# Performance work log

Measured on AMD Instinct MI355X. Metric: run time of the kernel, lower is better.

The kernel has to match this reference:

```python
"""One inference step of a hybrid decoder trunk (1 layer) for a prompt group and a sample group
sharing the same weights.

Layer (pre-RMSNorm, plain residual adds):
  xn = RMSNorm(h)
  z  = xn @ w_in  (single combined projection; columns partitioned among head groups)
      [ q (8x128) | k (8x128) | v (8x128) | g (1024) | u (1024) | vg (1024) ]
  retention head group (8 heads): rotary q/k, multi-scale decay gamma_h = 1 - 2^(-5-h),
      chunkwise-recurrent form (chunk 128), per-head RMS group norm, swish(g) gate -> 1024 ch
  chunk spatial-gating head group (8 groups x 128 ch): u*(W_s[g] vn + b[g]) inside 128-aligned chunks,
      W_s masked lower-triangular (diagonal included), vn = LayerNorm(gelu(vg)) -> 1024 ch
  h = h + concat(ret, gmlp) @ w_o
  ConvFFN: a = RMSNorm(h) @ w_up (2*D_FF), causal depthwise conv width 3 over positions,
      split -> silu(gate) * up -> @ w_down ; h = h + ffn
  per-layer embedding: h = h + (p[i] @ w_ple_proj) * sigmoid(RMSNorm(h) @ w_ple_gate)
Final RMSNorm.

Inputs:
  x_prompt (BATCH, SEQ, D_MODEL), x_sample (DEC_BATCH, DEC_SEQ, D_MODEL)
  p_prompt (DEPTH, BATCH, SEQ, 256), p_sample (DEPTH, DEC_BATCH, DEC_SEQ, 256)
  state_ret  (DEPTH, DEC_BATCH, RET_HEADS, RET_DK, RET_DV)  retention recurrent matrix state
  state_conv (DEPTH, DEC_BATCH, CONV_W-1, 2*D_FF)          last 2 up-projected rows of the ConvFFN
  weights with leading DEPTH axis, g_final (D_MODEL,)
Outputs (tuple):
  y_prompt          (BATCH, SEQ, D_MODEL)
  y_sample          (DEC_BATCH, DEC_SEQ, D_MODEL)
  ret_state_prompt  (DEPTH, BATCH, RET_HEADS, RET_DK, RET_DV)
  conv_state_prompt (DEPTH, BATCH, CONV_W-1, 2*D_FF)
  ret_state_sample  (DEPTH, DEC_BATCH, RET_HEADS, RET_DK, RET_DV)
  conv_state_sample (DEPTH, DEC_BATCH, CONV_W-1, 2*D_FF)
  gm_v_sample       (DEPTH, DEC_BATCH, DEC_SEQ, GM_WIDTH)  normalised v rows of the new chunk
"""
import math
import jax, jax.numpy as jnp
from jax import lax

D_MODEL = 2048
BATCH = 4
SEQ = 2048
DEPTH = 1
DEC_BATCH = 128
DEC_SEQ = 1
PAST_LEN = 16384

RET_HEADS = 8
RET_DK = 128
RET_DV = 128
RET_QK = RET_HEADS * RET_DK
RET_WIDTH = RET_HEADS * RET_DV
RET_CHUNK = 128
GM_GROUPS = 8
GM_GROUP_DIM = 128
GM_WIDTH = GM_GROUPS * GM_GROUP_DIM
GM_CHUNK = 128
MIX_WIDTH = RET_WIDTH + GM_WIDTH
IN_COLS = 2 * RET_QK + 2 * RET_WIDTH + 2 * GM_WIDTH
D_FF = 5632
CONV_W = 3
PLE_DIM = 256
ROPE_THETA = 10000.0
EPS = 1e-6


_SPLITS = [RET_QK, 2 * RET_QK, 2 * RET_QK + RET_WIDTH, 2 * RET_QK + 2 * RET_WIDTH,
           2 * RET_QK + 2 * RET_WIDTH + GM_WIDTH]


def _rmsnorm(x, g):
    x32 = x.astype(jnp.float32)
    y = x32 * lax.rsqrt(jnp.mean(x32 * x32, axis=-1, keepdims=True) + EPS)
    return (y * g.astype(jnp.float32)).astype(x.dtype)


def _layernorm(x, g, b):
    x32 = x.astype(jnp.float32)
    mu = jnp.mean(x32, axis=-1, keepdims=True)
    xc = x32 - mu
    y = xc * lax.rsqrt(jnp.mean(xc * xc, axis=-1, keepdims=True) + EPS)
    return (y * g.astype(jnp.float32) + b.astype(jnp.float32)).astype(x.dtype)


def _rope(x, pos):
    dh = x.shape[-1]
    half = dh // 2
    inv = ROPE_THETA ** (-jnp.arange(0, dh, 2, dtype=jnp.float32) / dh)
    ang = pos.astype(jnp.float32)[:, None] * inv[None, :]
    cos = jnp.cos(ang)[None, :, None, :]
    sin = jnp.sin(ang)[None, :, None, :]
    x1, x2 = x[..., :half], x[..., half:]
    return jnp.concatenate([x1 * cos - x2 * sin, x2 * cos + x1 * sin], axis=-1)


def _ret_chunk_len(L):
    if L % RET_CHUNK == 0:
        return RET_CHUNK
    if L < RET_CHUNK:
        return L
    return math.gcd(L, RET_CHUNK)


def _retention(q, k, v, S0):
    """Chunkwise-recurrent retention, exactly equal to S_t = gamma S_{t-1} + k_t v_t^T, o_t = q_t S_t.
    q, k: (B, L, H, DK) f32; v: (B, L, H, DV) f32; S0: (B, H, DK, DV) f32."""
    B, L, H, _ = q.shape
    c = _ret_chunk_len(L)
    n = L // c
    log_g = jnp.log1p(-jnp.exp2(-5.0 - jnp.arange(H, dtype=jnp.float32)))
    idx = jnp.arange(c, dtype=jnp.float32)
    diff = idx[:, None] - idx[None, :]
    dmask = jnp.where(diff >= 0, jnp.exp(log_g[:, None, None] * jnp.maximum(diff, 0.0)), 0.0)
    q_dec = jnp.exp(log_g[:, None] * (idx + 1.0))[..., None]
    k_dec = jnp.exp(log_g[:, None] * (c - 1.0 - idx))[..., None]
    c_dec = jnp.exp(log_g * c)[:, None, None]

    def to_chunks(t):
        return t.reshape(B, n, c, H, t.shape[-1]).transpose(1, 0, 3, 2, 4)

    def step(S, xs):
        qc, kc, vc = xs
        sc = jnp.einsum('bhid,bhjd->bhij', qc, kc) * dmask
        o = (jnp.einsum('bhij,bhje->bhie', sc, vc)
             + jnp.einsum('bhid,bhde->bhie', qc * q_dec, S))
        S = S * c_dec + jnp.einsum('bhjd,bhje->bhde', kc * k_dec, vc)
        return S, o

    S, o = lax.scan(step, S0, (to_chunks(q), to_chunks(k), to_chunks(v)))
    o = o.transpose(1, 0, 3, 2, 4).reshape(B, L, H, -1)
    return o, S


def _chunk_spatial(vn, ws, bs):
    """Per-group causal position mixing inside 128-aligned chunks.
    vn: (B, L, GM_WIDTH); ws: (G, C, C); bs: (G, C). Position within chunk = t mod C."""
    B, L, C = vn.shape
    c = L if L <= GM_CHUNK else GM_CHUNK
    Lp = -(-L // c) * c
    if Lp != L:
        vn = jnp.pad(vn, ((0, 0), (0, Lp - L), (0, 0)))
    n = Lp // c
    vr = vn.reshape(B, n, c, GM_GROUPS, GM_GROUP_DIM)
    mask = jnp.tril(jnp.ones((c, c), dtype=bool))
    wm = jnp.where(mask[None], ws[:, :c, :c], 0.0).astype(vn.dtype)
    out = jnp.einsum('gts,bnsgd->bntgd', wm, vr) + bs[:, :c].T.astype(vn.dtype)[None, None, :, :, None]
    return out.reshape(B, Lp, C)[:, :L]


def _layer(h, p, pos, S0, conv_buf, g_attn, w_in, gm_ln_g, gm_ln_b, gm_ws, gm_bs, w_o,
           g_ffn, w_up, conv_w, conv_b, w_down, g_ple, w_ple_gate, w_ple_proj):
    B, L, _ = h.shape
    dt = h.dtype
    xn = _rmsnorm(h, g_attn)
    z = xn @ w_in
    q, k, v, g, u, vg = jnp.split(z, _SPLITS, axis=-1)
    q = _rope(q.reshape(B, L, RET_HEADS, RET_DK).astype(jnp.float32), pos)
    k = _rope(k.reshape(B, L, RET_HEADS, RET_DK).astype(jnp.float32), pos) * (RET_DK ** -0.5)
    v = v.reshape(B, L, RET_HEADS, RET_DV).astype(jnp.float32)
    o, S_new = _retention(q, k, v, S0.astype(jnp.float32))
    o = o * lax.rsqrt(jnp.mean(o * o, axis=-1, keepdims=True) + EPS)
    ret_out = o.reshape(B, L, RET_WIDTH).astype(dt) * jax.nn.silu(g)
    u = jax.nn.gelu(u)
    vn = _layernorm(jax.nn.gelu(vg), gm_ln_g, gm_ln_b)
    gm_out = u * _chunk_spatial(vn, gm_ws, gm_bs)
    h = h + jnp.concatenate([ret_out, gm_out], axis=-1) @ w_o
    a = _rmsnorm(h, g_ffn) @ w_up
    a_ext = jnp.concatenate([conv_buf.astype(dt), a], axis=1)
    ac = (a_ext[:, 0:L] * conv_w[0] + a_ext[:, 1:L + 1] * conv_w[1]
          + a_ext[:, 2:L + 2] * conv_w[2] + conv_b)
    gate, up = jnp.split(ac, 2, axis=-1)
    h = h + (jax.nn.silu(gate) * up) @ w_down
    conv_new = a_ext[:, -(CONV_W - 1):]
    h = h + (p.astype(dt) @ w_ple_proj) * jax.nn.sigmoid(_rmsnorm(h, g_ple) @ w_ple_gate)
    return h, S_new, conv_new, vn


def setup_inputs(seed: int = 0) -> dict:
    key = jax.random.key(seed)
    ks = jax.random.split(key, 24)
    f32 = jnp.float32
    nrm = lambda k, shp, s: jax.random.normal(k, shp, f32) * s
    return {
        "x_prompt": nrm(ks[0], (BATCH, SEQ, D_MODEL), 1.0),
        "x_sample": nrm(ks[1], (DEC_BATCH, DEC_SEQ, D_MODEL), 1.0),
        "p_prompt": nrm(ks[2], (DEPTH, BATCH, SEQ, PLE_DIM), 1.0),
        "p_sample": nrm(ks[3], (DEPTH, DEC_BATCH, DEC_SEQ, PLE_DIM), 1.0),
        "state_ret": nrm(ks[4], (DEPTH, DEC_BATCH, RET_HEADS, RET_DK, RET_DV), 0.3),
        "state_conv": nrm(ks[5], (DEPTH, DEC_BATCH, CONV_W - 1, 2 * D_FF), 1.0),
        "g_attn": 1.0 + nrm(ks[6], (DEPTH, D_MODEL), 0.02),
        "w_in": nrm(ks[7], (DEPTH, D_MODEL, IN_COLS), D_MODEL ** -0.5),
        "gm_ln_g": 1.0 + nrm(ks[8], (DEPTH, GM_WIDTH), 0.02),
        "gm_ln_b": nrm(ks[9], (DEPTH, GM_WIDTH), 0.02),
        "gm_ws": nrm(ks[10], (DEPTH, GM_GROUPS, GM_CHUNK, GM_CHUNK), GM_CHUNK ** -0.5),
        "gm_bs": 1.0 + nrm(ks[11], (DEPTH, GM_GROUPS, GM_CHUNK), 0.02),
        "w_o": nrm(ks[12], (DEPTH, MIX_WIDTH, D_MODEL), MIX_WIDTH ** -0.5),
        "g_ffn": 1.0 + nrm(ks[13], (DEPTH, D_MODEL), 0.02),
        "w_up": nrm(ks[14], (DEPTH, D_MODEL, 2 * D_FF), D_MODEL ** -0.5),
        "conv_w": nrm(ks[15], (DEPTH, CONV_W, 2 * D_FF), CONV_W ** -0.5),
        "conv_b": nrm(ks[16], (DEPTH, 2 * D_FF), 0.02),
        "w_down": nrm(ks[17], (DEPTH, D_FF, D_MODEL), D_FF ** -0.5),
        "g_ple": 1.0 + nrm(ks[18], (DEPTH, D_MODEL), 0.02),
        "w_ple_gate": nrm(ks[19], (DEPTH, D_MODEL, D_MODEL), D_MODEL ** -0.5),
        "w_ple_proj": nrm(ks[20], (DEPTH, PLE_DIM, D_MODEL), PLE_DIM ** -0.5),
        "g_final": 1.0 + nrm(ks[21], (D_MODEL,), 0.02),
    }


def reference(x_prompt, x_sample, p_prompt, p_sample, state_ret, state_conv,
              g_attn, w_in, gm_ln_g, gm_ln_b, gm_ws, gm_bs, w_o, g_ffn, w_up, conv_w, conv_b,
              w_down, g_ple, w_ple_gate, w_ple_proj, g_final):
    Bp, Lp, _ = x_prompt.shape
    Bs, Ls, _ = x_sample.shape
    pos_p = jnp.arange(Lp, dtype=jnp.int32)
    pos_s = PAST_LEN + jnp.arange(Ls, dtype=jnp.int32)
    hp, hs = x_prompt, x_sample
    ret_p, conv_p, ret_s, conv_s, gmv_s = [], [], [], [], []
    for i in range(DEPTH):
        w = (g_attn[i], w_in[i], gm_ln_g[i], gm_ln_b[i], gm_ws[i], gm_bs[i], w_o[i],
             g_ffn[i], w_up[i], conv_w[i], conv_b[i], w_down[i], g_ple[i], w_ple_gate[i], w_ple_proj[i])
        S0p = jnp.zeros((Bp, RET_HEADS, RET_DK, RET_DV), jnp.float32)
        cb0p = jnp.zeros((Bp, CONV_W - 1, 2 * D_FF), x_prompt.dtype)
        hp, Sp, cp, _ = _layer(hp, p_prompt[i], pos_p, S0p, cb0p, *w)
        hs, Ss, cs, vs = _layer(hs, p_sample[i], pos_s, state_ret[i], state_conv[i], *w)
        ret_p.append(Sp.astype(state_ret.dtype))
        conv_p.append(cp.astype(state_conv.dtype))
        ret_s.append(Ss.astype(state_ret.dtype))
        conv_s.append(cs.astype(state_conv.dtype))
        gmv_s.append(vs)
    y_prompt = _rmsnorm(hp, g_final)
    y_sample = _rmsnorm(hs, g_final)
    return (y_prompt, y_sample, jnp.stack(ret_p), jnp.stack(conv_p),
            jnp.stack(ret_s), jnp.stack(conv_s), jnp.stack(gmv_s))
```

## Files before the change

### kernel.hip

```cpp
#include <hip/hip_runtime.h>
#include <hip/hip_cooperative_groups.h>
#include <cstdio>
#include <cstdint>
#include <cmath>
namespace cg = cooperative_groups;

#ifndef MK_N_LAUNCHES
#define MK_N_LAUNCHES 1
#endif

namespace pg8 {
#define PG8_LAS __attribute__((address_space(3)))
typedef unsigned short bf16_t;
typedef short bf16x8 __attribute__((ext_vector_type(8)));
typedef float f32x4 __attribute__((ext_vector_type(4)));
typedef unsigned u32x4 __attribute__((ext_vector_type(4)));
constexpr int BM = 256, BK = 64, HALF = 128, HTB = HALF * BK * 2  , STAGE_BYTES = 8 * HTB, NXCD = 8, WGM = 8;

__host__ __device__ __forceinline__ int lds_byte(int r, int c) { const int st = (r >> 4) * 2 + (c >> 5), rr = r & 15, cc = c & 31, ob = rr * 64 + cc * 2; return st * 1024 + (ob ^ (((ob >> 9) & 1) << 5)); }
__host__ __device__ __forceinline__ void stage_rc(int b, int& R, int& C) { const int st = b / 1024, sb = b % 1024, swz = sb ^ (((sb >> 9) & 1) << 5); R = (st >> 1) * 16 + swz / 64; C = (st & 1) * 32 + (swz % 64) / 2; }
__host__ __device__ __forceinline__ int perm32(int rho) { const int n = rho >> 4, i = rho & 15; return 8 * (i >> 2) + 4 * n + (i & 3); }

struct Unit { int pm, pn; };
struct Gemm { const bf16_t* A; const bf16_t* Bt; int M, N, K; };
// ... 170 lines not shown
__device__ __forceinline__ void xcd_barrier_complete(unsigned* bar, unsigned x, unsigned& nloc, unsigned& nx) {
    const unsigned G = gridDim.x * gridDim.y * gridDim.z;
    unsigned sum, cnt, mine, sp = 0u;
    for (;;) {
        sum = 0u; cnt = 0u; mine = 0u;
#pragma unroll
        for (unsigned j = 0; j < 16; ++j) { const unsigned c = xb_ld(&bar[XB_XCNT(j)]); sum += c; cnt += (c > 0u) ? 1u : 0u; mine = (j == x) ? c : mine; }
        if (sum == G) break;
        __builtin_amdgcn_s_sleep(1);
        if ((++sp & 255u) == 0u) { if (xb_ld(&bar[XB_TMO])) break; if (sp > XB_SPIN_CAP) { atomicAdd(&bar[XB_TMO], 1u); break; } }
    }
    nloc = mine > 0u ? mine : 1u; nx = cnt > 0u ? cnt : 1u;
}

__device__ __forceinline__ void xcd_barrier(const XcdBarrier& b) {
    asm volatile("s_waitcnt vmcnt(0)" ::: "memory");
    __syncthreads();
    if (threadIdx.x == 0) {
        unsigned* bar = b.bar;
        __builtin_amdgcn_s_waitcnt(0);
        unsigned nloc = b.st[0], nx = b.st[1];
        if (nloc == 0u) { xcd_barrier_complete(bar, b.x, nloc, nx); b.st[0] = nloc; b.st[1] = nx; }
        const unsigned old = xb_add(&bar[XB_XSUB(b.x)], 1u);
        const unsigned gen = old / nloc;
        if (old + 1u == (gen + 1u) * nloc) {
            __builtin_amdgcn_fence(__ATOMIC_RELEASE, "agent");
            asm volatile("s_waitcnt vmcnt(0)" ::: "memory");
            const unsigned og = xb_add(&bar[XB_TOP], 1u);
            const unsigned tg = og / nx;
            if (og + 1u == (tg + 1u) * nx) xb_add(&bar[XB_TOPGEN], 1u);
            else XB_SPIN(xb_ld(&bar[XB_TOPGEN]) == tg, bar);
            __builtin_amdgcn_fence(__ATOMIC_ACQUIRE, "agent");
            xb_add(&bar[XB_XGEN(b.x)], 1u);
            asm volatile("s_waitcnt vmcnt(0)" ::: "memory");
        } else {
            XB_SPIN(xb_ld(&bar[XB_XGEN(b.x)]) == gen, bar);
            __builtin_amdgcn_fence(__ATOMIC_ACQUIRE, "agent");
            asm volatile("s_waitcnt vmcnt(0)" ::: "memory");
        }
    }
    __syncthreads();
}

constexpr int MP = 8192, MS = 128, MT = MP + MS, D = 2048, NIN = 6144, NUP = 11264, DFF = 5632, PLE = 256, SEQ = 2048, NH = 8;
constexpr float EPS = 1e-6f;
constexpr int NPHASE = 10;
constexpr size_t MiB = 1u << 20;
constexpr size_t WS_BAR = 0, BAR_BYTES = 16384;
constexpr size_t WS_SS1 = 64 * 1024, WS_SS2 = 128 * 1024, WS_SS3 = 192 * 1024, WS_STATS = 256 * 1024;
constexpr size_t WS_RINV = 384 * 1024;
constexpr size_t WS_ROPE = 1 * MiB, WS_ROPES = 2 * MiB;
constexpr size_t WS_WIN = 4 * MiB, WS_WO = 28 * MiB, WS_WUP = 36 * MiB, WS_WDN = 80 * MiB, WS_WG = 102 * MiB, WS_WP = 110 * MiB;
constexpr size_t WS_AB = 112 * MiB, WS_PB = 145 * MiB, WS_MIX = 150 * MiB, WS_Z = 183 * MiB, WS_ACT = 183 * MiB, WS_KV = 281 * MiB, WS_PP = 281 * MiB;
constexpr size_t WS_RAW = 313 * MiB, WS_AS = 335 * MiB, WS_END = 346 * MiB;
static_assert(WS_AB + (size_t)MT * D * 2 <= WS_PB && WS_PB + (size_t)MT * PLE * 2 <= WS_MIX && WS_MIX + (size_t)MT * D * 2 <= WS_Z, "ws map 1");
static_assert(WS_Z + (size_t)MT * NIN * 2 <= WS_KV && WS_ACT + (size_t)MT * DFF * 2 <= WS_KV && WS_KV + (size_t)512 * 16384 * 4 <= WS_RAW, "ws map 2");
static_assert(WS_RAW + (size_t)128 * 4 * NUP * 4 <= WS_AS && WS_AS + (size_t)MS * NUP * 4 <= WS_END && WS_PP + (size_t)MT * D * 4 <= WS_END, "ws map 3");
constexpr size_t O_RETP = 17039360, O_CONVP = 17563648, O_RETS = 17653760, O_CONVS = 34430976, O_GMV = 37314560, O_END = 37445632;
constexpr int LDS_BYTES = 147456, MISC_OFF = LDS_BYTES - 256;
constexpr int LDP = 136;
constexpr int TILE_B = 128 * LDP * 2;

struct Params { const float* in[22]; float* out; unsigned char* ws; float log2g[8]; float invf[64]; int ph_lo, ph_hi, use_cg, pad; };

#define LDS_WAIT() asm volatile("s_waitcnt lgkmcnt(0)" ::: "memory")
__device__ __forceinline__ float lo16(unsigned u) { return __uint_as_float(u << 16); }
__device__ __forceinline__ float hi16(unsigned u) { return __uint_as_float(u & 0xffff0000u); }
__device__ __forceinline__ float bf2f(bf16 b) { return __uint_as_float((unsigned)b << 16); }
__device__ __forceinline__ unsigned pk2(float lo, float hi) { return pg8::cvt_pk_bf16(lo, hi); }
__device__ __forceinline__ bf16 f2bf(float f) { return (bf16)(pg8::cvt_pk_bf16(f, 0.f) & 0xffffu); }
__device__ __forceinline__ float sigmoid_(float x) { return __builtin_amdgcn_rcpf(1.0f + __builtin_amdgcn_exp2f(-1.44269504089f * x)); }
__device__ __forceinline__ float silu_(float x) { return x * sigmoid_(x); }
__device__ __forceinline__ float gelu_(float x) { return x * sigmoid_(1.5957691216f * (x + 0.044715f * x * x * x)); }
__device__ __forceinline__ float wave_sum(float v) {
#pragma unroll
    for (int o = 1; o < 64; o <<= 1) v += __shfl_xor(v, o);
    return v;
}
__device__ __forceinline__ void atomic_addf(float* p, float v) { (void)__hip_atomic_fetch_add(p, v, __ATOMIC_RELAXED, __HIP_MEMORY_SCOPE_AGENT); }
template <int CTRL> __device__ __forceinline__ float dppf(float x) { return __int_as_float(__builtin_amdgcn_mov_dpp(__float_as_int(x), CTRL, 0xf, 0xf, false)); }

using pg8::Unit;
struct EpiZ {
    static constexpr bool PERM = true, AFTER_DRAIN = false;
    bf16* Z;
    __device__ __forceinline__ void operator()(const f32x4 (&acc)[2][2][4][2], const Unit& u, int wr, int wc, int fr, int fq) const {
        const int row0 = u.pm * 256 + wr * 64 + fr, col0 = u.pn * 256 + wc * 32 + 8 * fq;
        const int mode = u.pn < 12 ? 0 : (u.pn < 16 ? 1 : 2);
#pragma unroll
        for (int ai = 0; ai < 2; ++ai)
#pragma unroll
            for (int m = 0; m < 4; ++m) { bf16* rowp = Z + (size_t)(row0 + ai * 128 + m * 16) * NIN + col0;
#pragma unroll
                for (int bj = 0; bj < 2; ++bj) { f32x4 v0 = acc[ai][bj][m][0], v1 = acc[ai][bj][m][1];
                    if (mode == 1) {
#pragma unroll
                        for (int j = 0; j < 4; ++j) { v0[j] = silu_(v0[j]); v1[j] = silu_(v1[j]); } }
                    else if (mode == 2) {
#pragma unroll
                        for (int j = 0; j < 4; ++j) { v0[j] = gelu_(v0[j]); v1[j] = gelu_(v1[j]); } }
                    v4u w; w.x = pk2(v0[0], v0[1]); w.y = pk2(v0[2], v0[3]); w.z = pk2(v1[0], v1[1]); w.w = pk2(v1[2], v1[3]);
                    *(v4u*)(rowp + bj * 128) = w; } }
    }
};
template <int BASE_BF16> struct EpiRes {
    const float* rowscale;
    static constexpr bool PERM = true, AFTER_DRAIN = false;
    const float* base; bf16* hb; float* ss;
    __device__ __forceinline__ void operator()(const f32x4 (&acc)[2][2][4][2], const Unit& u, int wr, int wc, int fr, int fq) const {
        const int row0 = u.pm * 256 + wr * 64 + fr, col0 = u.pn * 256 + wc * 32 + 8 * fq;
// ... 24 lines not shown
            for (int ai = 0; ai < 2; ++ai)
#pragma unroll
                for (int m = 0; m < 4; ++m) atomic_addf(ss + row0 + ai * 128 + m * 16, sacc[ai][m]); }
    }
};
struct EpiPP {
    static constexpr bool PERM = true, AFTER_DRAIN = false;
    bf16* pp;
    __device__ __forceinline__ void operator()(const f32x4 (&acc)[2][2][4][2], const Unit& u, int wr, int wc, int fr, int fq) const {
        const int row0 = u.pm * 256 + wr * 64 + fr, col0 = u.pn * 256 + wc * 32 + 8 * fq;
#pragma unroll
        for (int ai = 0; ai < 2; ++ai)
#pragma unroll
            for (int m = 0; m < 4; ++m) { if (row0 + ai * 128 + m * 16 >= MT) continue; bf16* rowp = pp + (size_t)(row0 + ai * 128 + m * 16) * D + col0;
#pragma unroll
                for (int bj = 0; bj < 2; ++bj) { const f32x4 v0 = acc[ai][bj][m][0], v1 = acc[ai][bj][m][1]; v4u w; w.x = pk2(v0[0], v0[1]); w.y = pk2(v0[2], v0[3]); w.z = pk2(v1[0], v1[1]); w.w = pk2(v1[2], v1[3]); *(v4u*)(rowp + bj * 128) = w; } }
    }
};
struct EpiGate {
    static constexpr bool PERM = true, AFTER_DRAIN = false;
    const bf16* pp; const bf16* hb; float* h; const float* ss2; float* ss3;
    __device__ __forceinline__ void operator()(const f32x4 (&acc)[2][2][4][2], const Unit& u, int wr, int wc, int fr, int fq) const {
        const int row0 = u.pm * 256 + wr * 64 + fr, col0 = u.pn * 256 + wc * 32 + 8 * fq;
        float sacc[2][4];
#pragma unroll
        for (int ai = 0; ai < 2; ++ai) {
            v4u hw[4][2], pw[4][2]; float r2[4];
#pragma unroll
            for (int m = 0; m < 4; ++m) { const int row = row0 + ai * 128 + m * 16; r2[m] = ss2[row];
#pragma unroll
                for (int bj = 0; bj < 2; ++bj) { hw[m][bj] = *(const v4u*)(hb + (size_t)row * D + col0 + bj * 128); pw[m][bj] = *(const v4u*)(pp + (size_t)row * D + col0 + bj * 128); } }
#pragma unroll
            for (int m = 0; m < 4; ++m) { const size_t off = (size_t)(row0 + ai * 128 + m * 16) * D + col0; float s = 0.f;
                const float rr = __builtin_amdgcn_rsqf(r2[m] * (1.0f / D) + EPS);
#pragma unroll
                for (int bj = 0; bj < 2; ++bj) { const v4u h4 = hw[m][bj], p4 = pw[m][bj];
                    const f32x4 hv0 = {lo16(h4.x), hi16(h4.x), lo16(h4.y), hi16(h4.y)}, hv1 = {lo16(h4.z), hi16(h4.z), lo16(h4.w), hi16(h4.w)};
                    const f32x4 pv0 = {lo16(p4.x), hi16(p4.x), lo16(p4.y), hi16(p4.y)}, pv1 = {lo16(p4.z), hi16(p4.z), lo16(p4.w), hi16(p4.w)};
                    const f32x4 a0 = acc[ai][bj][m][0], a1 = acc[ai][bj][m][1]; f32x4 o0, o1;
#pragma unroll
                    for (int j = 0; j < 4; ++j) { o0[j] = hv0[j] + pv0[j] * sigmoid_(rr * a0[j]); o1[j] = hv1[j] + pv1[j] * sigmoid_(rr * a1[j]); }
                    *(f32x4*)(h + off + bj * 128) = o0; *(f32x4*)(h + off + bj * 128 + 4) = o1;
                    s += ((o0[0] * o0[0] + o0[1] * o0[1]) + (o0[2] * o0[2] + o0[3] * o0[3])) + ((o1[0] * o1[0] + o1[1] * o1[1]) + (o1[2] * o1[2] + o1[3] * o1[3])); }
                s += __shfl_xor(s, 16); s += __shfl_xor(s, 32); sacc[ai][m] = s; }
            asm volatile("" ::: "memory"); }
        if (fq == 0) {
#pragma unroll
            for (int ai = 0; ai < 2; ++ai)
#pragma unroll
                for (int m = 0; m < 4; ++m) atomic_addf(ss3 + row0 + ai * 128 + m * 16, sacc[ai][m]); }
    }
};
struct EpiUp {
    static constexpr bool PERM = false, AFTER_DRAIN = false;
    bf16* act; float* raw; const float* ss1; const float* cw; const float* cb; LAS float* wl;
    __device__ __forceinline__ void operator()(const f32x4 (&acc)[2][2][4][2], const Unit& u, int wr, int wc, int fr, int fq) const {
        const int row0 = u.pm * 256 + wr * 64 + fr;
        LAS float* wb = wl + (wr * 4 + wc) * 256;
        { const int l = fq * 16 + fr, v = l >> 3, c4 = l & 7;
          const float* src = ((v & 3) == 3 ? cb : cw + (v & 3) * NUP) + (v >> 2) * DFF + u.pn * 128 + wc * 32 + 4 * c4;
          *(LAS f32x4*)(wb + v * 32 + 4 * c4) = *(const f32x4*)src; }
        float rs[2][4];
#pragma unroll
        for (int ai = 0; ai < 2; ++ai)
#pragma unroll
            for (int m = 0; m < 4; ++m) rs[ai][m] = __builtin_amdgcn_rsqf(ss1[row0 + ai * 128 + m * 16] * (1.0f / D) + EPS);
#pragma unroll
        for (int n = 0; n < 2; ++n) {
            const int cg_ = u.pn * 128 + wc * 32 + 16 * n + 4 * fq;
            const volatile LAS f32x4* wv = (const volatile LAS f32x4*)(wb + 16 * n + 4 * fq);
#pragma unroll
            for (int ai = 0; ai < 2; ++ai) {
                f32x4 l1g = {0.f, 0.f, 0.f, 0.f}, l2g = l1g, l1u = l1g, l2u = l1g;
#pragma unroll
                for (int m = 0; m < 4; ++m) {
                    const int row = row0 + ai * 128 + m * 16;
                    f32x4 sg;
                    { const f32x4 g = acc[ai][0][m][n] * rs[ai][m];
                      if (m == 0 && fr < 2) *(f32x4*)(raw + ((size_t)(row >> 6) * 4 + 2 + fr) * NUP + cg_) = g;
                      if (m == 3 && fr >= 14) *(f32x4*)(raw + ((size_t)(row >> 6) * 4 + (fr - 14)) * NUP + cg_) = g;
                      f32x4 r1, r2, x1, x2;
#pragma unroll
                      for (int j = 0; j < 4; ++j) { r1[j] = dppf<0x121>(g[j]); r2[j] = dppf<0x122>(g[j]); }
#pragma unroll
                      for (int j = 0; j < 4; ++j) { x1[j] = fr == 0 ? l1g[j] : r1[j]; x2[j] = fr < 2 ? l2g[j] : r2[j]; }
                      l1g = r1; l2g = r2;
                      const f32x4 w0 = wv[0], w1 = wv[8], w2 = wv[16], bb = wv[24];
                      const f32x4 ag = w0 * x2 + w1 * x1 + w2 * g + bb;
#pragma unroll
                      for (int j = 0; j < 4; ++j) sg[j] = silu_(ag[j]);
                      asm volatile("" : "+v"(sg)); }
                    f32x4 o;
                    { const f32x4 up = acc[ai][1][m][n] * rs[ai][m];
                      if (m == 0 && fr < 2) *(f32x4*)(raw + ((size_t)(row >> 6) * 4 + 2 + fr) * NUP + DFF + cg_) = up;
                      if (m == 3 && fr >= 14) *(f32x4*)(raw + ((size_t)(row >> 6) * 4 + (fr - 14)) * NUP + DFF + cg_) = up;
                      f32x4 r1, r2, x1, x2;
#pragma unroll
                      for (int j = 0; j < 4; ++j) { r1[j] = dppf<0x121>(up[j]); r2[j] = dppf<0x122>(up[j]); }
#pragma unroll
                      for (int j = 0; j < 4; ++j) { x1[j] = fr == 0 ? l1u[j] : r1[j]; x2[j] = fr < 2 ? l2u[j] : r2[j]; }
                      l1u = r1; l2u = r2;
                      const f32x4 w0 = wv[32], w1 = wv[40], w2 = wv[48], bb = wv[56];
                      o = (w0 * x2 + w1 * x1 + w2 * up + bb) * sg; }
                    v2u w; w.x = pk2(o[0], o[1]); w.y = pk2(o[2], o[3]);
                    *(v2u*)(act + (size_t)row * DFF + cg_) = w; } } }
    }
};

struct EpiAS {
    static constexpr bool PERM = false, AFTER_DRAIN = false;
    float* as; const float* ss1;
    __device__ __forceinline__ void operator()(const f32x4 (&acc)[2][2][4][2], const Unit& u, int wr, int wc, int fr, int fq) const {
#pragma unroll
        for (int m = 0; m < 4; ++m) { const int s_ = wr * 64 + m * 16 + fr; const float r = __builtin_amdgcn_rsqf(ss1[MP + s_] * (1.0f / D) + EPS);
#pragma unroll
            for (int n = 0; n < 2; ++n) { const int cg_ = u.pn * 128 + wc * 32 + 16 * n + 4 * fq;
                *(f32x4*)(as + (size_t)s_ * NUP + cg_) = acc[0][0][m][n] * r; *(f32x4*)(as + (size_t)s_ * NUP + DFF + cg_) = acc[0][1][m][n] * r; } }
    }
};
struct SampleOrder {
    int idx;
    __device__ __forceinline__ bool next(int i, Unit& u) const { if (i != 0 || idx < 0) return false; u.pm = MP / 256; u.pn = idx; return true; }
    __device__ __forceinline__ void a_ready(const Unit&) const {}
    __device__ __forceinline__ void done(const Unit&) const {}
};

struct ProjOrder {
    int first, nw;
    __device__ __forceinline__ bool next(int i, Unit& u) const { if (first < 0) return false; const int j = first + i * nw; if (j >= (MP / 256 + 1) * (D / 256)) return false; u.pm = j >> 3; u.pn = j & 7; return true; }
    __device__ __forceinline__ void a_ready(const Unit&) const {}
    __device__ __forceinline__ void done(const Unit&) const {}
};
template <int RT, int NK>
__device__ __forceinline__ void skinny_batch(f32x4 (&acc)[RT][2], const bf16* ap, const bf16* bp, int K) {
    bf16x8 bq[NK][2], aq[NK][RT];
#pragma unroll
    for (int kk = 0; kk < NK; ++kk) { bq[kk][0] = *(const bf16x8*)(bp + 32 * kk); bq[kk][1] = *(const bf16x8*)(bp + (size_t)16 * K + 32 * kk);
#pragma unroll
        for (int rt = 0; rt < RT; ++rt) aq[kk][rt] = *(const bf16x8*)(ap + (size_t)rt * 16 * K + 32 * kk); }
#pragma unroll
    for (int kk = 0; kk < NK; ++kk)
#pragma unroll
        for (int rt = 0; rt < RT; ++rt) { acc[rt][0] = __builtin_amdgcn_mfma_f32_16x16x32_bf16(bq[kk][0], aq[kk][rt], acc[rt][0], 0, 0, 0); acc[rt][1] = __builtin_amdgcn_mfma_f32_16x16x32_bf16(bq[kk][1], aq[kk][rt], acc[rt][1], 0, 0, 0); }
}
template <int RT, class F>
__device__ __forceinline__ void skinny_gemm(LAS unsigned char* lds, const bf16* A, const bf16* Bt, int N, int K, int u0, int ustride, const F& f) {
    const int tid = threadIdx.x, lane = tid & 63, w = tid >> 6, fr = lane & 15, fq = lane >> 4;
    constexpr int nrb = 8 / RT, ROWS = 16 * RT;
    const int nunits = nrb * (N / 32), kw = K / 8;
    LAS float* red = (LAS float*)lds;
    for (int u = u0; u < nunits; u += ustride) {
        const int rb = u % nrb, cb = u / nrb, row0 = rb * ROWS, col0 = cb * 32;
        f32x4 acc[RT][2];
#pragma unroll
        for (int rt = 0; rt < RT; ++rt) { acc[rt][0] = (f32x4){0.f, 0.f, 0.f, 0.f}; acc[rt][1] = (f32x4){0.f, 0.f, 0.f, 0.f}; }
        const bf16* ap = A + (size_t)(row0 + fr) * K + w * kw + 8 * fq;
        const bf16* bp = Bt + (size_t)(col0 + fr) * K + w * kw + 8 * fq;
        if constexpr (RT <= 2) {
            int k = 0;
            if (kw == 704) { skinny_batch<RT, 11>(acc, ap, bp, K); skinny_batch<RT, 11>(acc, ap + 352, bp + 352, K); k = 704; }
            for (; k + 256 <= kw; k += 256) skinny_batch<RT, 8>(acc, ap + k, bp + k, K);
            for (; k < kw; k += 32) skinny_batch<RT, 1>(acc, ap + k, bp + k, K);
        } else {
#pragma unroll 2
        for (int k = 0; k < kw; k += 32) {
            const bf16x8 b0 = *(const bf16x8*)(bp + k), b1 = *(const bf16x8*)(bp + (size_t)16 * K + k);
#pragma unroll
            for (int rt = 0; rt < RT; ++rt) { const bf16x8 av = *(const bf16x8*)(ap + (size_t)rt * 16 * K + k);
                acc[rt][0] = __builtin_amdgcn_mfma_f32_16x16x32_bf16(b0, av, acc[rt][0], 0, 0, 0);
                acc[rt][1] = __builtin_amdgcn_mfma_f32_16x16x32_bf16(b1, av, acc[rt][1], 0, 0, 0); }
        }
        }
#pragma unroll
        for (int rt = 0; rt < RT; ++rt)
#pragma unroll
            for (int ct = 0; ct < 2; ++ct) *(LAS f32x4*)(red + (w * ROWS + 16 * rt + fr) * 32 + 16 * ct + 4 * fq) = acc[rt][ct];
        __syncthreads();
#pragma unroll
        for (int it = 0; it < RT; ++it) { const int e = tid + 512 * it, r = e >> 5, c = e & 31; float v = 0.f;
#pragma unroll
            for (int ww = 0; ww < 8; ++ww) v += red[(ww * ROWS + r) * 32 + c];
            f(row0 + r, col0 + c, v); }
        __syncthreads();
    }
// ... 138 lines not shown
__device__ __forceinline__ void mm128_tt(f32x4 (&acc)[8], const LAS bf16* At, const LAS bf16* Bn, int wave, int lane) {
#pragma unroll
    for (int ks = 0; ks < 4; ++ks) {
        const bf16x8 a = tr_frag(At, wave, ks, lane);
#pragma unroll
        for (int ct = 0; ct < 8; ++ct) acc[ct] = __builtin_amdgcn_mfma_f32_16x16x32_bf16(tr_frag(Bn, ct, ks, lane), a, acc[ct], 0, 0, 0);
    }
}
__device__ __forceinline__ void tile_commit_N(LAS bf16* dst, const TileX& t, int tid) {
#pragma unroll
    for (int it = 0; it < 4; ++it) { const int idx = tid + 512 * it, j = idx >> 4, c8 = idx & 15; *(LAS v4u*)(dst + j * LDP + 8 * c8) = t.x[it]; }
}

__global__ void __launch_bounds__(512, 2) mk_fwd(Params a) {
    extern __shared__ __attribute__((aligned(16))) unsigned char lds_raw[];
    LAS unsigned char* lds = (LAS unsigned char*)lds_raw;
    const int tid = threadIdx.x, lane = tid & 63, wave = __builtin_amdgcn_readfirstlane(tid >> 6), fr = lane & 15, fq = lane >> 4;
    const int G = gridDim.x, blk = blockIdx.x;
    const int gw = blk * 8 + wave, NGW = G * 8;
    const int gt = blk * 512 + tid, NGT = G * 512;
    unsigned char* ws = a.ws;
#define x_p (a.in[0])
#define x_s (a.in[1])
#define p_p (a.in[2])
#define p_s (a.in[3])
#define state_ret (a.in[4])
#define state_conv (a.in[5])
#define gm_ln_g (a.in[8])
#define gm_ln_b (a.in[9])
#define gm_ws (a.in[10])
#define gm_bs (a.in[11])
#define conv_w (a.in[15])
#define conv_b (a.in[16])
#define g_final (a.in[21])
#define out (a.out)
#define SS1 ((float*)(ws + WS_SS1))
#define SS2 ((float*)(ws + WS_SS2))
#define SS3 ((float*)(ws + WS_SS3))
#define STATS ((float*)(ws + WS_STATS))
#define ROPE ((float*)(ws + WS_ROPE))
#define ROPES ((float*)(ws + WS_ROPES))
#define Win_t ((bf16*)(ws + WS_WIN))
#define Wo_t ((bf16*)(ws + WS_WO))
#define Wup_t ((bf16*)(ws + WS_WUP))
#define Wdn_t ((bf16*)(ws + WS_WDN))
#define Wg_t ((bf16*)(ws + WS_WG))
#define Wp_t ((bf16*)(ws + WS_WP))
#define AB ((bf16*)(ws + WS_AB))
#define PB ((bf16*)(ws + WS_PB))
#define MIX ((bf16*)(ws + WS_MIX))
#define Z ((bf16*)(ws + WS_Z))
#define ACT ((bf16*)(ws + WS_ACT))
#define KV ((float*)(ws + WS_KV))
#define PP ((bf16*)(ws + WS_MIX))
#define RAW ((float*)(ws + WS_RAW))
#define AS ((float*)(ws + WS_AS))

    volatile LAS unsigned* MISC = (volatile LAS unsigned*)(lds + MISC_OFF);
    if (tid < 64) MISC[tid] = 0u;
    __syncthreads();
    XcdBarrier bar; bar.bar = (unsigned*)(ws + WS_BAR); bar.x = 0; bar.st = nullptr;
    if (MK_N_LAUNCHES == 1) bar = xcd_barrier_post((unsigned*)(ws + WS_BAR), MISC + 8);
    const int lo = a.ph_lo, hi = a.ph_hi;
#ifndef PHMASK
#define PHMASK 0xffff
#endif
#define IN(k) (((PHMASK >> (k)) & 1) && lo <= (k) && (k) < hi)
#define SEAM(k) do { if (IN(k) && IN((k) + 1)) { if (a.use_cg) cg::this_grid().sync(); else xcd_barrier(bar); } } while (0)

    if (IN(0)) {
        LAS float* scr = (LAS float*)(lds + wave * 16640);
        constexpr int I_IN = (D / 64) * (NIN / 64);
        for (int it = gw; it < I_IN; it += NGW) transpose_item(a.in[7], D, NIN, a.in[6], Win_t, false, scr, it, lane);
        for (int m = gw; m < MT; m += NGW) rms_row_to_bf16(m < MP ? x_p + (size_t)m * D : x_s + (size_t)(m - MP) * D, AB + (size_t)m * D, (float*)(ws + WS_RINV) + m, lane);
        for (int i = gt; i < MT * PLE / 4; i += NGT) { const f32x4 v = __builtin_nontemporal_load(i < MP * PLE / 4 ? (const f32x4*)p_p + i : (const f32x4*)p_s + (i - MP * PLE / 4)); v2u w; w.x = pk2(v[0], v[1]); w.y = pk2(v[2], v[3]); ((v2u*)PB)[i] = w; }
        for (int i = gt; i < SEQ * 64 + 64; i += NGT) { const int pos = i < SEQ * 64 ? (i >> 6) : 16384, fi = i & 63;
            const float ang = (float)pos * a.invf[fi]; double t = (double)ang * 0.15915494309189535; t -= __builtin_rint(t); const float rev = (float)t;
            float* dst = i < SEQ * 64 ? ROPE + 2 * (size_t)i : ROPES + 2 * fi; dst[0] = __builtin_amdgcn_cosf(rev); dst[1] = __builtin_amdgcn_sinf(rev); }
        for (int i = gt; i < MT; i += NGT) { SS1[i] = 0.f; SS2[i] = 0.f; SS3[i] = 0.f; }
    }
    SEAM(0);

    if (IN(1)) {
        { pg8::Gemm g{AB, Win_t, MP, NIN, D}; pg8::StaticOrder S; S.init(MP, NIN, G, blk); EpiZ E{Z};
          pg8::gemm_phase<EpiZ, pg8::StaticOrder, true, true>(lds, g, S, E); }
        auto f = [&](int s, int n, float v) { const float o = n < 3072 ? v : (n < 4096 ? silu_(v) : gelu_(v)); Z[(size_t)(MP + s) * NIN + n] = f2bf(o); };
        skinny_gemm<8>(lds, AB + (size_t)MP * D, Win_t, NIN, D, blk, G, f);
    }
    SEAM(1);

    if (IN(2)) {
        for (int pass = 0; pass < 2; ++pass) {
        if ((pass ^ (blk & 1)) == 0) {
        { LAS float* qs = (LAS float*)lds; LAS float* ks = qs + 128; LAS float* vs = ks + 128; LAS float* red = vs + 128;
          const int e4 = tid & 31, dg = tid >> 5;
          for (int u = blk; u < MS * NH; u += G) { const int s = u >> 3, h = u & 7; const bf16* zr = Z + (size_t)(MP + s) * NIN;
            const float* S0 = state_ret + (size_t)u * 16384 + 4 * e4; float* S1 = out + O_RETS + (size_t)u * 16384 + 4 * e4;
            f32x4 s0[8];
#pragma unroll
            for (int i = 0; i < 8; ++i) s0[i] = __builtin_nontemporal_load((const f32x4*)(S0 + (dg + 16 * i) * 128));
            if (tid < 64) { const float c = ROPES[2 * tid], sn = ROPES[2 * tid + 1];
                const float q1 = bf2f(zr[128 * h + tid]), q2 = bf2f(zr[128 * h + 64 + tid]), k1 = bf2f(zr[1024 + 128 * h + tid]), k2 = bf2f(zr[1024 + 128 * h + 64 + tid]);
                qs[tid] = q1 * c - q2 * sn; qs[tid + 64] = q2 * c + q1 * sn; ks[tid] = (k1 * c - k2 * sn) * 0.08838834764831845f; ks[tid + 64] = (k2 * c + k1 * sn) * 0.08838834764831845f; }
            else if (tid < 192) vs[tid - 64] = bf2f(zr[2048 + 128 * h + tid - 64]);
            unsigned gg = 0u; if (tid < 64) gg = *(const unsigned*)(zr + 3072 + 128 * h + 2 * tid);
            __syncthreads();
            const float gamma = 1.0f - __builtin_amdgcn_exp2f((float)(-5 - h));
// ... 134 lines not shown
            mm128_nt(acc1, T1, T2, wave, lane);
            const float qd = __builtin_amdgcn_exp2f(l2g * (float)(i_ + 1)); float ssq = 0.f;
#pragma unroll
            for (int ct = 0; ct < 8; ++ct) { acc1[ct] = acc1[ct] + acc2[ct] * qd; ssq += (acc1[ct][0] * acc1[ct][0] + acc1[ct][1] * acc1[ct][1]) + (acc1[ct][2] * acc1[ct][2] + acc1[ct][3] * acc1[ct][3]); }
            ssq += __shfl_xor(ssq, 16); ssq += __shfl_xor(ssq, 32);
            const float rn = __builtin_amdgcn_rsqf(ssq * (1.0f / 128.0f) + EPS);
            bf16* mp = MIX + (R0 + i_) * D + 128 * h + 4 * fq;
#pragma unroll
            for (int ct = 0; ct < 8; ++ct) { v2u w;
                w.x = pk2(acc1[ct][0] * rn * lo16(gg[ct].x), acc1[ct][1] * rn * hi16(gg[ct].x)); w.y = pk2(acc1[ct][2] * rn * lo16(gg[ct].y), acc1[ct][3] * rn * hi16(gg[ct].y)); *(v2u*)(mp + 16 * ct) = w; }
            __syncthreads(); }
        for (int u = blk; u < 512; u += G) { const int b = u >> 7, c = (u >> 3) & 15, grp = u & 7; const size_t R0 = (size_t)b * SEQ + 128 * c;
            const int t_ = 16 * wave + fr, d8 = tid & 15;
            f32x4 wl[4][2]; v4u xv[4]; float st[4][2]; v2u uu[8]; float lg[8], lb[8];
#pragma unroll
            for (int it = 0; it < 4; ++it) { const int idx = tid + 512 * it, t = idx >> 4; const float* wp = gm_ws + (size_t)grp * 16384 + t * 128 + 8 * d8;
                wl[it][0] = *(const f32x4*)wp; wl[it][1] = *(const f32x4*)(wp + 4);
                xv[it] = *(const v4u*)(Z + (R0 + t) * NIN + 5120 + 128 * grp + 8 * d8); st[it][0] = STATS[2 * (R0 + t)]; st[it][1] = STATS[2 * (R0 + t) + 1]; }
#pragma unroll
            for (int j = 0; j < 8; ++j) { lg[j] = gm_ln_g[128 * grp + 8 * d8 + j]; lb[j] = gm_ln_b[128 * grp + 8 * d8 + j]; }
            const float bsv = gm_bs[grp * 128 + t_];
#pragma unroll
            for (int it = 0; it < 4; ++it) { const int idx = tid + 512 * it, t = idx >> 4;
                float wv[8] = {wl[it][0][0], wl[it][0][1], wl[it][0][2], wl[it][0][3], wl[it][1][0], wl[it][1][1], wl[it][1][2], wl[it][1][3]};
#pragma unroll
                for (int j = 0; j < 8; ++j) if (8 * d8 + j > t) wv[j] = 0.f;
                v4u w; w.x = pk2(wv[0], wv[1]); w.y = pk2(wv[2], wv[3]); w.z = pk2(wv[4], wv[5]); w.w = pk2(wv[6], wv[7]); *(LAS v4u*)(T0 + t * LDP + 8 * d8) = w;
                const float mean = st[it][0], rstd = st[it][1];
                v4u vw;
#pragma unroll
                for (int p = 0; p < 4; ++p) vw[p] = pk2((lo16(xv[it][p]) - mean) * rstd * lg[2 * p] + lb[2 * p], (hi16(xv[it][p]) - mean) * rstd * lg[2 * p + 1] + lb[2 * p + 1]);
                *(LAS v4u*)(T1 + t * LDP + 8 * d8) = vw; }
            __syncthreads();
            { const bf16* up = Z + (R0 + t_) * NIN + 4096 + 128 * grp + 4 * fq;
#pragma unroll
              for (int ct = 0; ct < 8; ++ct) uu[ct] = *(const v2u*)(up + 16 * ct); }
            f32x4 acc[8];
#pragma unroll
            for (int ct = 0; ct < 8; ++ct) acc[ct] = (f32x4){0.f, 0.f, 0.f, 0.f};
            mm128_nt(acc, T0, T1, wave, lane);
            bf16* mp = MIX + (R0 + t_) * D + 1024 + 128 * grp + 4 * fq;
#pragma unroll
            for (int ct = 0; ct < 8; ++ct) { v2u w;
                w.x = pk2((acc[ct][0] + bsv) * lo16(uu[ct].x), (acc[ct][1] + bsv) * hi16(uu[ct].x)); w.y = pk2((acc[ct][2] + bsv) * lo16(uu[ct].y), (acc[ct][3] + bsv) * hi16(uu[ct].y)); *(v2u*)(mp + 16 * ct) = w; }
            __syncthreads(); }
        }
        if (blk & 1) convert_rest();
    }
    SEAM(3);

    if (IN(4)) {
        { pg8::Gemm g{MIX, Wo_t, MP, D, D}; pg8::StaticOrder S; S.init(MP, D, G, blk); EpiRes<2> E{(const float*)(ws + WS_RINV), nullptr, AB, SS1};
          pg8::gemm_phase<EpiRes<2>, pg8::StaticOrder, true, true>(lds, g, S, E); }
        auto f = [&](int s, int n, float v) { const float o = x_s[(size_t)s * D + n] + v; AB[(size_t)(MP + s) * D + n] = f2bf(o);
            const float q = half_wave_sum(o * o); if ((lane & 31) == 0) atomic_addf(SS1 + MP + s, q); };
        skinny_gemm<2>(lds, MIX + (size_t)MP * D, Wo_t, D, D, blk, G, f);
    }
    SEAM(4);

    if (IN(5)) {
        { pg8::Gemm g{AB, Wup_t, MP, NUP, D}; pg8::StaticOrder S; S.init(MP, NUP, G, blk); EpiUp E{ACT, RAW, SS1, conv_w, conv_b, (LAS float*)(lds + 131072)};
          pg8::gemm_phase<EpiUp, pg8::StaticOrder, true, true>(lds, g, S, E); }
        { pg8::Gemm g{AB, Wup_t, MP + 256, NUP, D}; SampleOrder S{(blk >= 128 && blk - 128 < NUP / 256) ? blk - 128 : -1}; EpiAS E{AS, SS1};
          pg8::gemm_phase<EpiAS, SampleOrder, true, true>(lds, g, S, E); }
        { int Kp = PLE; asm volatile("" : "+s"(Kp));
          constexpr int nbusy = (MP / 256 * (NUP / 256) + NUP / 256) - 5 * 256;
          pg8::Gemm g{PB, Wp_t, MP + 256, D, Kp}; ProjOrder S{blk >= nbusy ? blk - nbusy : -1, 256 - nbusy}; EpiPP E{PP};
          pg8::gemm_phase<EpiPP, ProjOrder, true, true>(lds, g, S, E); }
    }
    SEAM(5);

    if (IN(6)) {
        for (int i = gt; i < 128 * 2 * (DFF / 4); i += NGT) { const int c4 = i % (DFF / 4), gr = i / (DFF / 4), rr = gr & 1, Gp = gr >> 1, c = 4 * c4; const bool first = (Gp & 31) == 0;
            const float* rg = RAW + (size_t)Gp * 4 * NUP; const float* rp = rg - 4 * NUP; const f32x4 z4 = {0.f, 0.f, 0.f, 0.f};
            f32x4 a0g, a0u, a1g, a1u, a2g, a2u;
            a0g = *(const f32x4*)(rg + (2 + rr) * NUP + c); a0u = *(const f32x4*)(rg + (2 + rr) * NUP + DFF + c);
            if (rr) { a1g = *(const f32x4*)(rg + 2 * NUP + c); a1u = *(const f32x4*)(rg + 2 * NUP + DFF + c); a2g = first ? z4 : *(const f32x4*)(rp + NUP + c); a2u = first ? z4 : *(const f32x4*)(rp + NUP + DFF + c); }
            else { a1g = first ? z4 : *(const f32x4*)(rp + NUP + c); a1u = first ? z4 : *(const f32x4*)(rp + NUP + DFF + c); a2g = first ? z4 : *(const f32x4*)(rp + c); a2u = first ? z4 : *(const f32x4*)(rp + DFF + c); }
            const f32x4 ag = *(const f32x4*)(conv_w + c) * a2g + *(const f32x4*)(conv_w + NUP + c) * a1g + *(const f32x4*)(conv_w + 2 * NUP + c) * a0g + *(const f32x4*)(conv_b + c);
            const f32x4 au = *(const f32x4*)(conv_w + DFF + c) * a2u + *(const f32x4*)(conv_w + NUP + DFF + c) * a1u + *(const f32x4*)(conv_w + 2 * NUP + DFF + c) * a0u + *(const f32x4*)(conv_b + DFF + c);
            v2u w; w.x = pk2(silu_(ag[0]) * au[0], silu_(ag[1]) * au[1]); w.y = pk2(silu_(ag[2]) * au[2], silu_(ag[3]) * au[3]);
            *(v2u*)(ACT + (size_t)(64 * Gp + rr) * DFF + c) = w; }
        for (int i = gt; i < MS * (DFF / 4); i += NGT) { const int c4 = i % (DFF / 4), s = i / (DFF / 4), c = 4 * c4;
            const float* sc0 = state_conv + (size_t)s * 2 * NUP; const float* sc1 = sc0 + NUP; const float* as = AS + (size_t)s * NUP;
            const f32x4 a0g = *(const f32x4*)(as + c), a0u = *(const f32x4*)(as + DFF + c), a1g = *(const f32x4*)(sc1 + c), a1u = *(const f32x4*)(sc1 + DFF + c), a2g = *(const f32x4*)(sc0 + c), a2u = *(const f32x4*)(sc0 + DFF + c);
            const f32x4 ag = *(const f32x4*)(conv_w + c) * a2g + *(const f32x4*)(conv_w + NUP + c) * a1g + *(const f32x4*)(conv_w + 2 * NUP + c) * a0g + *(const f32x4*)(conv_b + c);
            const f32x4 au = *(const f32x4*)(conv_w + DFF + c) * a2u + *(const f32x4*)(conv_w + NUP + DFF + c) * a1u + *(const f32x4*)(conv_w + 2 * NUP + DFF + c) * a0u + *(const f32x4*)(conv_b + DFF + c);
            v2u w; w.x = pk2(silu_(ag[0]) * au[0], silu_(ag[1]) * au[1]); w.y = pk2(silu_(ag[2]) * au[2], silu_(ag[3]) * au[3]);
            *(v2u*)(ACT + (size_t)(MP + s) * DFF + c) = w;
            float* cs = out + O_CONVS + (size_t)s * 2 * NUP; *(f32x4*)(cs + c) = a1g; *(f32x4*)(cs + DFF + c) = a1u; *(f32x4*)(cs + NUP + c) = a0g; *(f32x4*)(cs + NUP + DFF + c) = a0u; }
        for (int i = gt; i < 4 * 2 * (NUP / 4); i += NGT) { const int c4 = i % (NUP / 4), bk = i / (NUP / 4), b = bk >> 1, k = bk & 1;
            *(f32x4*)(out + O_CONVP + (size_t)bk * NUP + 4 * c4) = *(const f32x4*)(RAW + ((size_t)(32 * b + 31) * 4 + k) * NUP + 4 * c4); }
    }
    SEAM(6);

    if (IN(7)) {
        { pg8::Gemm g{ACT, Wdn_t, MP, D, DFF}; pg8::StaticOrder S; S.init(MP, D, G, blk); EpiRes<1> E{nullptr, nullptr, AB, SS2};
          pg8::gemm_phase<EpiRes<1>, pg8::StaticOrder, true, true>(lds, g, S, E); }
        auto f = [&](int s, int n, float v) { const size_t o_ = (size_t)(MP + s) * D + n; const float o = bf2f(AB[o_]) + v; AB[o_] = f2bf(o);
            const float q = half_wave_sum(o * o); if ((lane & 31) == 0) atomic_addf(SS2 + MP + s, q); };
        skinny_gemm<2>(lds, ACT + (size_t)MP * DFF, Wdn_t, D, DFF, blk, G, f);
    }
    SEAM(7);

    if (IN(8)) {
#ifndef T_B
        { pg8::Gemm g{AB, Wg_t, MP, D, D}; pg8::StaticOrder S; S.init(MP, D, G, blk); EpiGate E{PP, AB, out, SS2, SS3};
          pg8::gemm_phase<EpiGate, pg8::StaticOrder, true, true>(lds, g, S, E); }
#endif
#ifndef T_D
        auto f2 = [&](int s, int n, float v) { const size_t o_ = (size_t)(MP + s) * D + n; const float r2 = __builtin_amdgcn_rsqf(SS2[MP + s] * (1.0f / D) + EPS);
            const float o = bf2f(AB[o_]) + bf2f(PP[o_]) * sigmoid_(r2 * v); out[o_] = o; const float q = half_wave_sum(o * o); if ((lane & 31) == 0) atomic_addf(SS3 + MP + s, q); };
        skinny_gemm<2>(lds, AB + (size_t)MP * D, Wg_t, D, D, blk, G, f2);
#endif
    }
    SEAM(8);

    if (IN(9)) {
        { const f32x4* gr = (const f32x4*)g_final + lane; f32x4 gv[8];
#pragma unroll
// ... 87 lines not shown
```

Measured before the change: 1.095 ms.

## Move sample Wo GEMM into FFN phase on spare blocks and widen EpiUp stores

The skinny sample-row output-projection GEMM moves out of phase 4. It now runs at the start of phase 5 on the last 8 blocks using the tiled GEMM path with a new residual epilogue. Blocks that later consume those rows for the sample up-projection spin on a counter until all 8 producers finish, so the work overlaps with the prompt up-projection instead of taking its own serial step. The PLE projection is moved to its own workspace region with fewer worker blocks. EpiUp switches to permuted columns so each lane writes 16-byte stores instead of 8-byte ones. The costs are fewer blocks for PLE work and a spin-wait dependency with a timeout.

```diff
diff --git a/kernel.hip b/kernel.hip
--- a/kernel.hip
+++ b/kernel.hip
@@ -246,10 +246,10 @@
 constexpr size_t WS_ROPE = 1 * MiB, WS_ROPES = 2 * MiB;
 constexpr size_t WS_WIN = 4 * MiB, WS_WO = 28 * MiB, WS_WUP = 36 * MiB, WS_WDN = 80 * MiB, WS_WG = 102 * MiB, WS_WP = 110 * MiB;
 constexpr size_t WS_AB = 112 * MiB, WS_PB = 145 * MiB, WS_MIX = 150 * MiB, WS_Z = 183 * MiB, WS_ACT = 183 * MiB, WS_KV = 281 * MiB, WS_PP = 281 * MiB;
-constexpr size_t WS_RAW = 313 * MiB, WS_AS = 335 * MiB, WS_END = 346 * MiB;
+constexpr size_t WS_RAW = 314 * MiB, WS_AS = 336 * MiB, WS_END = 346 * MiB;
 static_assert(WS_AB + (size_t)MT * D * 2 <= WS_PB && WS_PB + (size_t)MT * PLE * 2 <= WS_MIX && WS_MIX + (size_t)MT * D * 2 <= WS_Z, "ws map 1");
 static_assert(WS_Z + (size_t)MT * NIN * 2 <= WS_KV && WS_ACT + (size_t)MT * DFF * 2 <= WS_KV && WS_KV + (size_t)512 * 16384 * 4 <= WS_RAW, "ws map 2");
-static_assert(WS_RAW + (size_t)128 * 4 * NUP * 4 <= WS_AS && WS_AS + (size_t)MS * NUP * 4 <= WS_END && WS_PP + (size_t)MT * D * 4 <= WS_END, "ws map 3");
+static_assert(WS_RAW + (size_t)128 * 4 * NUP * 4 <= WS_AS && WS_AS + (size_t)MS * NUP * 4 <= WS_END && WS_PP + (size_t)MT * D * 2 <= WS_RAW, "ws map 3");
 constexpr size_t O_RETP = 17039360, O_CONVP = 17563648, O_RETS = 17653760, O_CONVS = 34430976, O_GMV = 37314560, O_END = 37445632;
 constexpr int LDS_BYTES = 147456, MISC_OFF = LDS_BYTES - 256;
 constexpr int LDP = 136;
@@ -380,7 +380,7 @@
     }
 };
 struct EpiUp {
-    static constexpr bool PERM = false, AFTER_DRAIN = false;
+    static constexpr bool PERM = true, AFTER_DRAIN = false;
     bf16* act; float* raw; const float* ss1; const float* cw; const float* cb; LAS float* wl;
     __device__ __forceinline__ void operator()(const f32x4 (&acc)[2][2][4][2], const Unit& u, int wr, int wc, int fr, int fq) const {
         const int row0 = u.pm * 256 + wr * 64 + fr;
@@ -393,16 +393,20 @@
         for (int ai = 0; ai < 2; ++ai)
 #pragma unroll
             for (int m = 0; m < 4; ++m) rs[ai][m] = __builtin_amdgcn_rsqf(ss1[row0 + ai * 128 + m * 16] * (1.0f / D) + EPS);
-#pragma unroll
-        for (int n = 0; n < 2; ++n) {
-            const int cg_ = u.pn * 128 + wc * 32 + 16 * n + 4 * fq;
-            const volatile LAS f32x4* wv = (const volatile LAS f32x4*)(wb + 16 * n + 4 * fq);
-#pragma unroll
-            for (int ai = 0; ai < 2; ++ai) {
-                f32x4 l1g = {0.f, 0.f, 0.f, 0.f}, l2g = l1g, l1u = l1g, l2u = l1g;
-#pragma unroll
-                for (int m = 0; m < 4; ++m) {
-                    const int row = row0 + ai * 128 + m * 16;
+        const int cg0 = u.pn * 128 + wc * 32 + 8 * fq;
+        const volatile LAS f32x4* wv = (const volatile LAS f32x4*)(wb + 8 * fq);
+#pragma unroll
+        for (int ai = 0; ai < 2; ++ai) {
+            f32x4 l1g[2], l2g[2], l1u[2], l2u[2];
+#pragma unroll
+            for (int n = 0; n < 2; ++n) { l1g[n] = (f32x4){0.f, 0.f, 0.f, 0.f}; l2g[n] = l1g[n]; l1u[n] = l1g[n]; l2u[n] = l1g[n]; }
+#pragma unroll
+            for (int m = 0; m < 4; ++m) {
+                const int row = row0 + ai * 128 + m * 16;
+                v4u wo;
+#pragma unroll
+                for (int n = 0; n < 2; ++n) {
+                    const int cg_ = cg0 + 4 * n;
                     f32x4 sg;
                     { const f32x4 g = acc[ai][0][m][n] * rs[ai][m];
                       if (m == 0 && fr < 2) *(f32x4*)(raw + ((size_t)(row >> 6) * 4 + 2 + fr) * NUP + cg_) = g;
@@ -411,9 +415,9 @@
 #pragma unroll
                       for (int j = 0; j < 4; ++j) { r1[j] = dppf<0x121>(g[j]); r2[j] = dppf<0x122>(g[j]); }
 #pragma unroll
-                      for (int j = 0; j < 4; ++j) { x1[j] = fr == 0 ? l1g[j] : r1[j]; x2[j] = fr < 2 ? l2g[j] : r2[j]; }
-                      l1g = r1; l2g = r2;
-                      const f32x4 w0 = wv[0], w1 = wv[8], w2 = wv[16], bb = wv[24];
+                      for (int j = 0; j < 4; ++j) { x1[j] = fr == 0 ? l1g[n][j] : r1[j]; x2[j] = fr < 2 ? l2g[n][j] : r2[j]; }
+                      l1g[n] = r1; l2g[n] = r2;
+                      const f32x4 w0 = wv[n], w1 = wv[8 + n], w2 = wv[16 + n], bb = wv[24 + n];
                       const f32x4 ag = w0 * x2 + w1 * x1 + w2 * g + bb;
 #pragma unroll
                       for (int j = 0; j < 4; ++j) sg[j] = silu_(ag[j]);
@@ -426,12 +430,12 @@
 #pragma unroll
                       for (int j = 0; j < 4; ++j) { r1[j] = dppf<0x121>(up[j]); r2[j] = dppf<0x122>(up[j]); }
 #pragma unroll
-                      for (int j = 0; j < 4; ++j) { x1[j] = fr == 0 ? l1u[j] : r1[j]; x2[j] = fr < 2 ? l2u[j] : r2[j]; }
-                      l1u = r1; l2u = r2;
-                      const f32x4 w0 = wv[32], w1 = wv[40], w2 = wv[48], bb = wv[56];
+                      for (int j = 0; j < 4; ++j) { x1[j] = fr == 0 ? l1u[n][j] : r1[j]; x2[j] = fr < 2 ? l2u[n][j] : r2[j]; }
+                      l1u[n] = r1; l2u[n] = r2;
+                      const f32x4 w0 = wv[32 + n], w1 = wv[40 + n], w2 = wv[48 + n], bb = wv[56 + n];
                       o = (w0 * x2 + w1 * x1 + w2 * up + bb) * sg; }
-                    v2u w; w.x = pk2(o[0], o[1]); w.y = pk2(o[2], o[3]);
-                    *(v2u*)(act + (size_t)row * DFF + cg_) = w; } } }
+                    wo[2 * n] = pk2(o[0], o[1]); wo[2 * n + 1] = pk2(o[2], o[3]); }
+                *(v4u*)(act + (size_t)row * DFF + cg0) = wo; } }
     }
 };
 
@@ -458,6 +462,22 @@
     __device__ __forceinline__ bool next(int i, Unit& u) const { if (first < 0) return false; const int j = first + i * nw; if (j >= (MP / 256 + 1) * (D / 256)) return false; u.pm = j >> 3; u.pn = j & 7; return true; }
     __device__ __forceinline__ void a_ready(const Unit&) const {}
     __device__ __forceinline__ void done(const Unit&) const {}
+};
+struct EpiResS {
+    static constexpr bool PERM = true, AFTER_DRAIN = false;
+    const float* xs; bf16* hb; float* ss;
+    __device__ __forceinline__ void operator()(const f32x4 (&acc)[2][2][4][2], const Unit& u, int wr, int wc, int fr, int fq) const {
+        const int col0 = u.pn * 256 + wc * 32 + 8 * fq;
+#pragma unroll
+        for (int m = 0; m < 4; ++m) { const int s_ = wr * 64 + m * 16 + fr; float s = 0.f;
+#pragma unroll
+            for (int bj = 0; bj < 2; ++bj) { const size_t o_ = (size_t)s_ * D + col0 + bj * 128;
+                const f32x4 o0 = *(const f32x4*)(xs + o_) + acc[0][bj][m][0], o1 = *(const f32x4*)(xs + o_ + 4) + acc[0][bj][m][1];
+                v4u w; w.x = pk2(o0[0], o0[1]); w.y = pk2(o0[2], o0[3]); w.z = pk2(o1[0], o1[1]); w.w = pk2(o1[2], o1[3]); *(v4u*)(hb + o_) = w;
+                s += ((o0[0] * o0[0] + o0[1] * o0[1]) + (o0[2] * o0[2] + o0[3] * o0[3])) + ((o1[0] * o1[0] + o1[1] * o1[1]) + (o1[2] * o1[2] + o1[3] * o1[3])); }
+            s += __shfl_xor(s, 16); s += __shfl_xor(s, 32);
+            if (fq == 0) atomic_addf(ss + s_, s); }
+    }
 };
 template <int RT, int NK>
 __device__ __forceinline__ void skinny_batch(f32x4 (&acc)[RT][2], const bf16* ap, const bf16* bp, int K) {
@@ -702,7 +722,7 @@
 #define Z ((bf16*)(ws + WS_Z))
 #define ACT ((bf16*)(ws + WS_ACT))
 #define KV ((float*)(ws + WS_KV))
-#define PP ((bf16*)(ws + WS_MIX))
+#define PP ((bf16*)(ws + WS_PP))
 #define RAW ((float*)(ws + WS_RAW))
 #define AS ((float*)(ws + WS_AS))
 
@@ -943,20 +963,28 @@
     if (IN(4)) {
         { pg8::Gemm g{MIX, Wo_t, MP, D, D}; pg8::StaticOrder S; S.init(MP, D, G, blk); EpiRes<2> E{(const float*)(ws + WS_RINV), nullptr, AB, SS1};
           pg8::gemm_phase<EpiRes<2>, pg8::StaticOrder, true, true>(lds, g, S, E); }
-        auto f = [&](int s, int n, float v) { const float o = x_s[(size_t)s * D + n] + v; AB[(size_t)(MP + s) * D + n] = f2bf(o);
-            const float q = half_wave_sum(o * o); if ((lane & 31) == 0) atomic_addf(SS1 + MP + s, q); };
-        skinny_gemm<2>(lds, MIX + (size_t)MP * D, Wo_t, D, D, blk, G, f);
     }
     SEAM(4);
 
     if (IN(5)) {
+        unsigned* p3s_cnt = (unsigned*)(ws + WS_BAR) + 3584;
+        if (blk >= 248) {
+            { pg8::Gemm g{MIX, Wo_t, MP + 256, D, D}; SampleOrder S{blk - 248}; EpiResS E{x_s, AB + (size_t)MP * D, SS1 + MP};
+              pg8::gemm_phase<EpiResS, SampleOrder, true, true>(lds, g, S, E); }
+            asm volatile("s_waitcnt vmcnt(0)" ::: "memory"); __syncthreads();
+            if (tid == 0) { __builtin_amdgcn_fence(__ATOMIC_RELEASE, "agent"); asm volatile("s_waitcnt vmcnt(0)" ::: "memory"); (void)__hip_atomic_fetch_add(p3s_cnt, 1u, __ATOMIC_RELAXED, __HIP_MEMORY_SCOPE_AGENT); }
+        }
         { pg8::Gemm g{AB, Wup_t, MP, NUP, D}; pg8::StaticOrder S; S.init(MP, NUP, G, blk); EpiUp E{ACT, RAW, SS1, conv_w, conv_b, (LAS float*)(lds + 131072)};
           pg8::gemm_phase<EpiUp, pg8::StaticOrder, true, true>(lds, g, S, E); }
+        if (blk >= 128 && blk - 128 < NUP / 256) {
+            if (tid == 0) { unsigned spins = 0; while (__hip_atomic_load(p3s_cnt, __ATOMIC_RELAXED, __HIP_MEMORY_SCOPE_AGENT) < 8u) { __builtin_amdgcn_s_sleep(4); if (++spins > (1u << 22)) break; } }
+            __syncthreads();
+            __builtin_amdgcn_fence(__ATOMIC_ACQUIRE, "agent"); asm volatile("s_waitcnt vmcnt(0)" ::: "memory"); }
         { pg8::Gemm g{AB, Wup_t, MP + 256, NUP, D}; SampleOrder S{(blk >= 128 && blk - 128 < NUP / 256) ? blk - 128 : -1}; EpiAS E{AS, SS1};
           pg8::gemm_phase<EpiAS, SampleOrder, true, true>(lds, g, S, E); }
         { int Kp = PLE; asm volatile("" : "+s"(Kp));
           constexpr int nbusy = (MP / 256 * (NUP / 256) + NUP / 256) - 5 * 256;
-          pg8::Gemm g{PB, Wp_t, MP + 256, D, Kp}; ProjOrder S{blk >= nbusy ? blk - nbusy : -1, 256 - nbusy}; EpiPP E{PP};
+          pg8::Gemm g{PB, Wp_t, MP + 256, D, Kp}; ProjOrder S{(blk >= nbusy && blk < 248) ? blk - nbusy : -1, 248 - nbusy}; EpiPP E{PP};
           pg8::gemm_phase<EpiPP, ProjOrder, true, true>(lds, g, S, E); }
     }
     SEAM(5);
```

Result: no change. 1.074 ms (-2.0%).
